# Kernel optimization log

Hardware: AMD Instinct MI355X
Metric: run time of the kernel (lower is better)

The kernel has to match this reference:

```python
import jax, jax.numpy as jnp
from jax import lax
import numpy as np


D_MODEL = 1024
BATCH = 16
SEQ = 2048
DEPTH = 1

CHUNK = 64
Q_BLOCK = 128
MLA_HEADS = 8
QK_NOPE_DIM = 64
QK_ROPE_DIM = 32
V_HEAD_DIM = 64
Q_LORA_RANK = 256
KV_LORA_RANK = 128
ATTN_WIDTH = MLA_HEADS * V_HEAD_DIM
CONV_WIDTH = D_MODEL - ATTN_WIDTH
CONV_GROUPS = 8
SHORT_CONV_K = 3
D_FF = 2816
FFN_CONV_K = 3
ROPE_THETA = 10000.0
RMS_EPS = 1e-6
LN_EPS = 1e-5
DEEPNORM_ALPHA = (2.0 * DEPTH) ** 0.25
DEEPNORM_BETA = (8.0 * DEPTH) ** -0.25
IN_PROJ_WIDTH = Q_LORA_RANK + KV_LORA_RANK + QK_ROPE_DIM + 3 * CONV_WIDTH


def layer_norm(x, g=None, b=None):
    xf = x.astype(jnp.float32)
    mu = jnp.mean(xf, axis=-1, keepdims=True)
    var = jnp.mean(jnp.square(xf - mu), axis=-1, keepdims=True)
    y = (xf - mu) * lax.rsqrt(var + LN_EPS)
    if g is not None:
        y = y * g.astype(jnp.float32) + b.astype(jnp.float32)
    return y.astype(x.dtype)


def rms_norm(x, g):
    xf = x.astype(jnp.float32)
    y = xf * lax.rsqrt(jnp.mean(jnp.square(xf), axis=-1, keepdims=True) + RMS_EPS)
    return (y * g.astype(jnp.float32)).astype(x.dtype)


def group_rms_norm(y, n_groups, g):
    B, S, W = y.shape
    yf = y.reshape(B, S, n_groups, W // n_groups).astype(jnp.float32)
    yf = yf * lax.rsqrt(jnp.mean(jnp.square(yf), axis=-1, keepdims=True) + RMS_EPS)
    return (yf.reshape(B, S, W) * g.astype(jnp.float32)).astype(y.dtype)


def rope_cos_sin(positions, dim, dtype):
    inv_freq = ROPE_THETA ** (-jnp.arange(0, dim, 2, dtype=jnp.float32) / dim)
    ang = positions.astype(jnp.float32)[..., None] * inv_freq
    return jnp.cos(ang).astype(dtype), jnp.sin(ang).astype(dtype)


def apply_rope(x, cos, sin):
    x1, x2 = jnp.split(x, 2, axis=-1)
    return jnp.concatenate([x1 * cos - x2 * sin, x2 * cos + x1 * sin], axis=-1)


def causal_dwconv(u, w, b):
    K = w.shape[0]
    S = u.shape[1]
    up = jnp.pad(u, ((0, 0), (K - 1, 0), (0, 0)))
    y = b
    for k in range(K):
        y = y + w[k] * up[:, k:k + S]
    return y


def chunk_causal_mla_attention(q_nope, q_rope, k_nope, k_rope, v):
    B, S, H, _ = q_nope.shape
    nb = S // Q_BLOCK
    scale = (QK_NOPE_DIM + QK_ROPE_DIM) ** -0.5
    key_chunk = jnp.arange(S) // CHUNK

    def to_blocks(t):
        return t.reshape((B, nb, Q_BLOCK) + t.shape[2:]).swapaxes(0, 1)

    def block(args):
        qn, qr, bi = args
        s = (jnp.einsum('bqhd,bkhd->bhqk', qn, k_nope)
             + jnp.einsum('bqhr,bkr->bhqk', qr, k_rope)).astype(jnp.float32) * scale
        q_chunk = (bi * Q_BLOCK + jnp.arange(Q_BLOCK)) // CHUNK
        allowed = key_chunk[None, :] <= q_chunk[:, None]
        s = jnp.where(allowed[None, None], s, -1e30)
        p = jax.nn.softmax(s, axis=-1).astype(v.dtype)
        return jnp.einsum('bhqk,bkhd->bqhd', p, v)

    out = lax.map(block, (to_blocks(q_nope), to_blocks(q_rope), jnp.arange(nb)))
    return out.swapaxes(0, 1).reshape(B, S, H * V_HEAD_DIM)


def hybrid_mixer(h, cos, sin, w_in, q_norm_g, w_q_up, kv_norm_g, w_kv_up,
                 conv_w, conv_b, out_norm_g, w_out):
    B, S, _ = h.shape
    proj = h @ w_in
    splits = np.cumsum([Q_LORA_RANK, KV_LORA_RANK, QK_ROPE_DIM, CONV_WIDTH, CONV_WIDTH]).tolist()
    c_q, c_kv, k_rope_raw, gate_b, gate_c, conv_v = jnp.split(proj, splits, axis=-1)

    q = (rms_norm(c_q, q_norm_g) @ w_q_up).reshape(B, S, MLA_HEADS, QK_NOPE_DIM + QK_ROPE_DIM)
    q_nope, q_rope = q[..., :QK_NOPE_DIM], q[..., QK_NOPE_DIM:]
    q_rope = apply_rope(q_rope, cos[:, :, None, :], sin[:, :, None, :])
    kv = (rms_norm(c_kv, kv_norm_g) @ w_kv_up).reshape(B, S, MLA_HEADS, QK_NOPE_DIM + V_HEAD_DIM)
    k_nope, v = kv[..., :QK_NOPE_DIM], kv[..., QK_NOPE_DIM:]
    k_rope = apply_rope(k_rope_raw, cos, sin)
    y_attn = chunk_causal_mla_attention(q_nope, q_rope, k_nope, k_rope, v)

    y_conv = gate_b * causal_dwconv(gate_c * conv_v, conv_w, conv_b)

    y = jnp.concatenate([group_rms_norm(y_attn, MLA_HEADS, out_norm_g[:ATTN_WIDTH]),
                         group_rms_norm(y_conv, CONV_GROUPS, out_norm_g[ATTN_WIDTH:])], axis=-1)
    return y @ w_out


def conv_ffn(h, w_up, ffn_conv_w, ffn_conv_b, w_down):
    u = causal_dwconv(h @ w_up, ffn_conv_w, ffn_conv_b)
    g, val = jnp.split(u, 2, axis=-1)
    return (jax.nn.silu(g) * val) @ w_down


def setup_inputs(seed: int = 0) -> dict:
    key = jax.random.key(seed)
    ks = jax.random.split(key, 24)
    L, D = DEPTH, D_MODEL

    def nrm(k, shape, scale):
        return jax.random.normal(k, shape, jnp.float32) * scale

    def gain(k, shape):
        return 1.0 + 0.02 * jax.random.normal(k, shape, jnp.float32)

    offsets = jax.random.randint(ks[2], (BATCH,), 0, 4096, dtype=jnp.int32)
    positions = offsets[:, None] + jnp.arange(SEQ, dtype=jnp.int32)[None, :]
    return {
        'x': nrm(ks[0], (BATCH, SEQ, D), 1.0),
        'c': nrm(ks[1], (BATCH, D), 1.0),
        'positions': positions,
        'w_ada': nrm(ks[3], (L, D, 6 * D), D ** -0.5),
        'b_ada': nrm(ks[4], (L, 6 * D), 0.02),
        'w_in': nrm(ks[5], (L, D, IN_PROJ_WIDTH), D ** -0.5),
        'q_norm_g': gain(ks[6], (L, Q_LORA_RANK)),
        'w_q_up': nrm(ks[7], (L, Q_LORA_RANK, MLA_HEADS * (QK_NOPE_DIM + QK_ROPE_DIM)), Q_LORA_RANK ** -0.5),
        'kv_norm_g': gain(ks[8], (L, KV_LORA_RANK)),
        'w_kv_up': nrm(ks[9], (L, KV_LORA_RANK, MLA_HEADS * (QK_NOPE_DIM + V_HEAD_DIM)), KV_LORA_RANK ** -0.5),
        'conv_w': nrm(ks[10], (L, SHORT_CONV_K, CONV_WIDTH), SHORT_CONV_K ** -0.5),
        'conv_b': nrm(ks[11], (L, CONV_WIDTH), 0.02),
        'out_norm_g': gain(ks[12], (L, D)),
        'w_out': nrm(ks[13], (L, D, D), D ** -0.5 * DEEPNORM_BETA),
        'ln1_g': gain(ks[14], (L, D)),
        'ln1_b': nrm(ks[15], (L, D), 0.02),
        'w_up': nrm(ks[16], (L, D, 2 * D_FF), D ** -0.5),
        'ffn_conv_w': nrm(ks[17], (L, FFN_CONV_K, 2 * D_FF), FFN_CONV_K ** -0.5),
        'ffn_conv_b': nrm(ks[18], (L, 2 * D_FF), 0.02),
        'w_down': nrm(ks[19], (L, D_FF, D), D_FF ** -0.5 * DEEPNORM_BETA),
        'ln2_g': gain(ks[20], (L, D)),
        'ln2_b': nrm(ks[21], (L, D), 0.02),
    }


def reference(x, c, positions, w_ada, b_ada, w_in, q_norm_g, w_q_up, kv_norm_g, w_kv_up,
              conv_w, conv_b, out_norm_g, w_out, ln1_g, ln1_b, w_up, ffn_conv_w, ffn_conv_b,
              w_down, ln2_g, ln2_b):
    cos, sin = rope_cos_sin(positions, QK_ROPE_DIM, x.dtype)
    c_act = jax.nn.silu(c)
    for l in range(DEPTH):
        mod = c_act @ w_ada[l] + b_ada[l]
        shift_m, scale_m, gate_m, shift_f, scale_f, gate_f = [m[:, None, :] for m in jnp.split(mod, 6, axis=-1)]
        h = layer_norm(x) * (1.0 + scale_m) + shift_m
        mix = hybrid_mixer(h, cos, sin, w_in[l], q_norm_g[l], w_q_up[l], kv_norm_g[l], w_kv_up[l],
                           conv_w[l], conv_b[l], out_norm_g[l], w_out[l])
        x = layer_norm(DEEPNORM_ALPHA * x + gate_m * mix, ln1_g[l], ln1_b[l])
        h = layer_norm(x) * (1.0 + scale_f) + shift_f
        ff = conv_ffn(h, w_up[l], ffn_conv_w[l], ffn_conv_b[l], w_down[l])
        x = layer_norm(DEEPNORM_ALPHA * x + gate_f * ff, ln2_g[l], ln2_b[l])
    return x
```

## Files before the change

kernel.hip:

```cpp
#include <hip/hip_runtime.h>
#include <cstdio>
#include <cstdint>

#define LAS __attribute__((address_space(3)))
#define GAS __attribute__((address_space(1)))
typedef unsigned short bf16_t;
typedef short bf16x8 __attribute__((ext_vector_type(8)));
typedef short s16x4 __attribute__((ext_vector_type(4)));
typedef float f32x4 __attribute__((ext_vector_type(4)));
typedef float f32x2 __attribute__((ext_vector_type(2)));
typedef float f32x16 __attribute__((ext_vector_type(16)));
typedef unsigned u32x4 __attribute__((ext_vector_type(4)));
typedef unsigned u32x2 __attribute__((ext_vector_type(2)));
typedef GAS unsigned gu32;

#ifndef MK_N_LAUNCHES
#define MK_N_LAUNCHES 1
#endif

constexpr int D = 1024, NB = 16, SEQ = 2048, T = NB * SEQ, NH = 8, DFF = 2816, UPW = 2 * DFF;
constexpr int PW = 2048;
constexpr int QW = 768, INW = 1952;
constexpr float ALPHA = 1.189207115002721f;
constexpr float QSCALE = 0.10206207261596575f * 1.4426950408889634f;
constexpr float LOG2E = 1.4426950408889634f;

constexpr size_t MiB = 1u << 20;
constexpr size_t WS_CTL = 0, CTL_ZERO_BYTES = 64 * 1024;
constexpr size_t WS_MOD = 1 * MiB;
constexpr size_t WS_ROPE = 2 * MiB;
constexpr size_t WS_SSQQ = 6 * MiB;
constexpr size_t WS_SSQKV = 6 * MiB + 512 * 1024;
constexpr size_t WS_WIN = 8 * MiB;
constexpr size_t WS_WQ = 12 * MiB;
constexpr size_t WS_WKV = 12 * MiB + 512 * 1024;
constexpr size_t WS_WOUT = 13 * MiB;
constexpr size_t WS_WUP = 15 * MiB;
constexpr size_t WS_WDN = 26 * MiB;
constexpr size_t WS_HB = 32 * MiB;
constexpr size_t WS_FF = 32 * MiB;
constexpr size_t WS_P = 96 * MiB;
constexpr size_t WS_MIX = 96 * MiB;
constexpr size_t WS_Q = 224 * MiB;
constexpr size_t WS_KN = 272 * MiB;
constexpr size_t WS_KR = 304 * MiB;
constexpr size_t WS_V = 306 * MiB;
constexpr size_t WS_Y = 338 * MiB;
constexpr size_t WS_X1 = 338 * MiB;
constexpr size_t WS_ACT = 96 * MiB;
constexpr size_t WS_E = 272 * MiB;
constexpr size_t WS_END = 402 * MiB;
constexpr int CW_BAR = 1024;

constexpr int RING_BYTES = 131072, LDSCTL_OFF = RING_BYTES, MISC_OFF = LDSCTL_OFF + 320, LDS_BYTES = 147456;

__device__ __forceinline__ unsigned cvt_pk_bf16(float lo, float hi) { unsigned r; asm volatile("v_cvt_pk_bf16_f32 %0, %1, %2" : "=v"(r) : "v"(lo), "v"(hi)); return r; }
__device__ __forceinline__ float bf_lo(unsigned u) { return __uint_as_float(u << 16); }
__device__ __forceinline__ float bf_hi(unsigned u) { return __uint_as_float(u & 0xffff0000u); }
__device__ __forceinline__ float fexp2(float x) { return __builtin_amdgcn_exp2f(x); }
__device__ __forceinline__ float frcp(float x) { return __builtin_amdgcn_rcpf(x); }
__device__ __forceinline__ float silu_f(float v) { return v * frcp(1.f + fexp2(-LOG2E * v)); }
__device__ __forceinline__ float wave_sum(float v) {
#pragma unroll
    for (int o = 1; o < 64; o <<= 1) v += __shfl_xor(v, o);
    return v;
}

namespace pg8 {
constexpr int BM = 256, BK = 64, HALF = 128, HTB = HALF * BK * 2, STAGE_BYTES = 8 * HTB, NXCD = 8, WGM = 8;
__host__ __device__ __forceinline__ int lds_byte(int r, int c) { const int st = (r >> 4) * 2 + (c >> 5), rr = r & 15, cc = c & 31, ob = rr * 64 + cc * 2; return st * 1024 + (ob ^ (((ob >> 9) & 1) << 5)); }
__host__ __device__ __forceinline__ void stage_rc(int b, int& R, int& C) { const int st = b / 1024, sb = b % 1024, swz = sb ^ (((sb >> 9) & 1) << 5); R = (st >> 1) * 16 + swz / 64; C = (st & 1) * 32 + (swz % 64) / 2; }
__host__ __device__ __forceinline__ int perm32(int rho) { const int n = rho >> 4, i = rho & 15; return 8 * (i >> 2) + 4 * n + (i & 3); }

struct Unit { int pm, pn; };
// ... 91 lines not shown
    }
    PG8_WAIT_V(0);
    if constexpr (!ALIGN_EPI) { if (wr == 0) PG8_BAR; }
    PG8_BAR;
#undef PG8_SA
#undef PG8_SB
#undef PG8_STAGE
#undef PG8_LDA
#undef PG8_LDB
#undef PG8_MMA
#undef PG8_WAIT_V
#undef PG8_WAIT_L
#undef PG8_BAR
#undef PG8_SCHED
}

typedef f32x4 Acc[2][2][4][2];

struct EpiStore { static constexpr bool HAS_PREFETCH = false;
    bf16_t* O; int ldc;
    __device__ __forceinline__ void operator()(const Acc& acc, const Unit& u, int wr, int wc, int fr, int fq) const {
        const int row0 = u.pm * BM + wr * 64 + fr, col0 = u.pn * BM + wc * 32 + 8 * fq;
#pragma unroll
        for (int ai = 0; ai < 2; ++ai)
#pragma unroll
            for (int m = 0; m < 4; ++m) { bf16_t* rowp = O + (size_t)(row0 + ai * HALF + m * 16) * ldc + col0;
#pragma unroll
                for (int bj = 0; bj < 2; ++bj) { const f32x4 v0 = acc[ai][bj][m][0], v1 = acc[ai][bj][m][1];
                    u32x4 w; w.x = cvt_pk_bf16(v0[0], v0[1]); w.y = cvt_pk_bf16(v0[2], v0[3]); w.z = cvt_pk_bf16(v1[0], v1[1]); w.w = cvt_pk_bf16(v1[2], v1[3]);
                    *(u32x4*)(rowp + bj * HALF) = w; } }
    }
};

struct EpiP { static constexpr bool HAS_PREFETCH = false;
    bf16_t* O; float* ssq_q; float* ssq_kv;
    __device__ __forceinline__ void operator()(const Acc& acc, const Unit& u, int wr, int wc, int fr, int fq) const {
        EpiStore st{O, PW}; st(acc, u, wr, wc, fr, fq);
        if (u.pn <= 1) {
            const int row0 = u.pm * BM + wr * 64 + fr; float* dst = (u.pn == 0) ? ssq_q : ssq_kv;
#pragma unroll
            for (int ai = 0; ai < 2; ++ai)
#pragma unroll
                for (int m = 0; m < 4; ++m) { float s = 0.f;
#pragma unroll
                    for (int n = 0; n < 2; ++n) { const f32x4 a = acc[ai][0][m][n]; s += (a[0] * a[0] + a[1] * a[1]) + (a[2] * a[2] + a[3] * a[3]); }
                    if (u.pn == 0) {
#pragma unroll
                        for (int n = 0; n < 2; ++n) { const f32x4 a = acc[ai][1][m][n]; s += (a[0] * a[0] + a[1] * a[1]) + (a[2] * a[2] + a[3] * a[3]); } }
                    s += __shfl_xor(s, 16); s += __shfl_xor(s, 32);
                    if (fq == 0) dst[(size_t)(row0 + ai * HALF + m * 16) * 4 + wc] = s; }
        }
    }
};

struct EpiQ { static constexpr bool HAS_PREFETCH = false;
    bf16_t* Q; const float* ssq; const float* rope;
    __device__ __forceinline__ void operator()(const Acc& acc, const Unit& u, int wr, int wc, int fr, int fq) const {
        const int row0 = u.pm * BM + wr * 64 + fr;
#pragma unroll
        for (int bj = 0; bj < 2; ++bj) { const int g = 8 * u.pn + 4 * bj + wc; const bool is_rope = (g % 3) == 2;
            bf16_t* qcol = Q + 32 * g;
            if (!is_rope) {
#pragma unroll
                for (int ai = 0; ai < 2; ++ai)
#pragma unroll
                    for (int m = 0; m < 4; ++m) { const int t = row0 + ai * HALF + m * 16;
                        const f32x4 sp = *(const f32x4*)(ssq + (size_t)t * 4);
                        const float f = rsqrtf(((sp[0] + sp[1]) + (sp[2] + sp[3])) * (1.f / 256.f) + 1e-6f) * QSCALE;
                        const f32x4 v0 = acc[ai][bj][m][0] * f, v1 = acc[ai][bj][m][1] * f;
                        u32x4 w; w.x = cvt_pk_bf16(v0[0], v0[1]); w.y = cvt_pk_bf16(v0[2], v0[3]); w.z = cvt_pk_bf16(v1[0], v1[1]); w.w = cvt_pk_bf16(v1[2], v1[3]);
                        *(u32x4*)(qcol + (size_t)t * QW + 8 * fq) = w;
                        if (m & 1) asm volatile("" ::: "memory"); }
            } else {
#pragma unroll
                for (int ai = 0; ai < 2; ++ai)
#pragma unroll
                    for (int m = 0; m < 4; ++m) { const int t = row0 + ai * HALF + m * 16;
                        const f32x4 sp = *(const f32x4*)(ssq + (size_t)t * 4);
                        const float f = rsqrtf(((sp[0] + sp[1]) + (sp[2] + sp[3])) * (1.f / 256.f) + 1e-6f) * QSCALE;
                        const f32x4 cs = *(const f32x4*)(rope + (size_t)t * 32 + 4 * fq), sn = *(const f32x4*)(rope + (size_t)t * 32 + 16 + 4 * fq);
                        const f32x4 a0 = acc[ai][bj][m][0], a1 = acc[ai][bj][m][1];
                        const f32x4 o1 = (a0 * cs - a1 * sn) * f, o2 = (a1 * cs + a0 * sn) * f;
                        u32x2 w1, w2; w1.x = cvt_pk_bf16(o1[0], o1[1]); w1.y = cvt_pk_bf16(o1[2], o1[3]); w2.x = cvt_pk_bf16(o2[0], o2[1]); w2.y = cvt_pk_bf16(o2[2], o2[3]);
                        *(u32x2*)(qcol + (size_t)t * QW + 4 * fq) = w1; *(u32x2*)(qcol + (size_t)t * QW + 16 + 4 * fq) = w2;
                        if (m & 1) asm volatile("" ::: "memory"); }
            } }
    }
};

struct EpiKV { static constexpr bool HAS_PREFETCH = false;
    bf16_t* KN; bf16_t* V; const float* ssq;
    __device__ __forceinline__ void operator()(const Acc& acc, const Unit& u, int wr, int wc, int fr, int fq) const {
        const int row0 = u.pm * BM + wr * 64 + fr; const int b = u.pm >> 3;
#pragma unroll
        for (int bj = 0; bj < 2; ++bj) { const int g = 8 * u.pn + 4 * bj + wc, head = g >> 2, part = g & 3;
            char* base = (part < 2) ? (char*)KN + (4 * part + fq) * 1024 + fr * 16 : (char*)V + (part - 2) * 4096 + fr * 64 + fq * 16;
            const int mstep = (part < 2) ? 256 : 1024;
            base += (size_t)(b * 8 + head) * 32 * 8192;
#pragma unroll
            for (int ai = 0; ai < 2; ++ai) { const int tile = (4 * u.pm + 2 * ai + wr) & 31;
#pragma unroll
                for (int m = 0; m < 4; ++m) { const int t = row0 + ai * HALF + m * 16;
                    const f32x4 sp = *(const f32x4*)(ssq + (size_t)t * 4);
                    const float f = rsqrtf(((sp[0] + sp[1]) + (sp[2] + sp[3])) * (1.f / 128.f) + 1e-6f);
                    const f32x4 v0 = acc[ai][bj][m][0] * f, v1 = acc[ai][bj][m][1] * f;
                    u32x4 w; w.x = cvt_pk_bf16(v0[0], v0[1]); w.y = cvt_pk_bf16(v0[2], v0[3]); w.z = cvt_pk_bf16(v1[0], v1[1]); w.w = cvt_pk_bf16(v1[2], v1[3]);
                    *(u32x4*)(base + (size_t)tile * 8192 + m * mstep) = w;
                    if (m & 1) asm volatile("" ::: "memory"); } } }
    }
};

template <int CTRL> __device__ __forceinline__ float dppf(float v) { return __builtin_bit_cast(float, __builtin_amdgcn_update_dpp(0, __builtin_bit_cast(int, v), CTRL, 0xf, 0xf, true)); }
template <int CTRL> __device__ __forceinline__ f32x4 dpp4(f32x4 v) { f32x4 r; r[0] = dppf<CTRL>(v[0]); r[1] = dppf<CTRL>(v[1]); r[2] = dppf<CTRL>(v[2]); r[3] = dppf<CTRL>(v[3]); return r; }

constexpr int CW_LDS = RING_BYTES + 1024;
struct EpiUp { static constexpr bool HAS_PREFETCH = true;
    bf16_t* ACT; float* E; const float* cw; const float* cb;
    __device__ __forceinline__ void prefetch(const Unit& u, int buf, LAS unsigned char* lds, int wid, int lane) const {
        if (wid < 4) { const float* base = (wid < 3) ? cw + (size_t)wid * UPW : cb;
            const float* src = base + 128 * u.pn + ((lane & 32) ? DFF : 0) + 4 * (lane & 31);
            __builtin_amdgcn_global_load_lds((const unsigned*)src, (LAS unsigned*)(lds + CW_LDS + buf * 4096 + wid * 1024), 16, 0, 0); }
    }
    __device__ __forceinline__ void run(const Acc& acc, const Unit& u, int wr, int wc, int fr, int fq, LAS unsigned char* lds, int buf) const {
        const int cl = 32 * wc + 8 * fq;
        const int cbase = 128 * u.pn + cl;
        const LAS float* wl = (const LAS float*)(lds + CW_LDS + buf * 4096) + cl;
        u32x2 res0[2][4];
#pragma unroll
        for (int n = 0; n < 2; ++n) { const int c0 = cbase + 4 * n;
            const f32x4 wg0 = *(const LAS f32x4*)(wl + 4 * n), wg1 = *(const LAS f32x4*)(wl + 256 + 4 * n), wg2 = *(const LAS f32x4*)(wl + 512 + 4 * n), bg = *(const LAS f32x4*)(wl + 768 + 4 * n);
            const f32x4 wv0 = *(const LAS f32x4*)(wl + 128 + 4 * n), wv1 = *(const LAS f32x4*)(wl + 384 + 4 * n), wv2 = *(const LAS f32x4*)(wl + 640 + 4 * n), bv = *(const LAS f32x4*)(wl + 896 + 4 * n);
#pragma unroll
            for (int ai = 0; ai < 2; ++ai) { f32x4 pg1 = {0.f, 0.f, 0.f, 0.f}, pg2 = pg1, pv1 = pg1, pv2 = pg1;
                const int blk = 4 * u.pm + 2 * ai + wr;
#pragma unroll
                for (int m = 0; m < 4; ++m) { const f32x4 gcur = acc[ai][0][m][n], vcur = acc[ai][1][m][n];
                    const f32x4 rg1 = dpp4<0x121>(gcur), rg2 = dpp4<0x122>(gcur), rv1 = dpp4<0x121>(vcur), rv2 = dpp4<0x122>(vcur);
                    const f32x4 g1 = (fr >= 1) ? rg1 : pg1, g2 = (fr >= 2) ? rg2 : pg2, v1 = (fr >= 1) ? rv1 : pv1, v2 = (fr >= 2) ? rv2 : pv2;
                    const f32x4 cg = bg + wg0 * g2 + wg1 * g1 + wg2 * gcur, cv = bv + wv0 * v2 + wv1 * v1 + wv2 * vcur;
                    f32x4 a; a[0] = silu_f(cg[0]) * cv[0]; a[1] = silu_f(cg[1]) * cv[1]; a[2] = silu_f(cg[2]) * cv[2]; a[3] = silu_f(cg[3]) * cv[3];
                    u32x2 w; w.x = cvt_pk_bf16(a[0], a[1]); w.y = cvt_pk_bf16(a[2], a[3]);
// ... 168 lines not shown
    if (threadIdx.x == 0) {
        unsigned* bar = b.bar;
        __builtin_amdgcn_s_waitcnt(0);
        unsigned nloc = b.st[0], nx = b.st[1];
        if (nloc == 0u) { xcd_barrier_complete(bar, b.x, nloc, nx); b.st[0] = nloc; b.st[1] = nx; }
        const unsigned old = xb_add(&bar[XB_XSUB(b.x)], 1u);
        const unsigned gen = old / nloc;
        if (old + 1u == (gen + 1u) * nloc) {
            __builtin_amdgcn_fence(__ATOMIC_RELEASE, "agent");
            asm volatile("s_waitcnt vmcnt(0)" ::: "memory");
            const unsigned og = xb_add(&bar[XB_TOP], 1u);
            const unsigned tg = og / nx;
            if (og + 1u == (tg + 1u) * nx) xb_add(&bar[XB_TOPGEN], 1u);
            else XB_SPIN(xb_ld(&bar[XB_TOPGEN]) == tg, bar);
            __builtin_amdgcn_fence(__ATOMIC_ACQUIRE, "agent");
            xb_add(&bar[XB_XGEN(b.x)], 1u);
            asm volatile("s_waitcnt vmcnt(0)" ::: "memory");
        } else {
            XB_SPIN(xb_ld(&bar[XB_XGEN(b.x)]) == gen, bar);
            __builtin_amdgcn_fence(__ATOMIC_ACQUIRE, "agent");
            asm volatile("s_waitcnt vmcnt(0)" ::: "memory");
        }
    }
    __syncthreads();
}

struct Args { const float* in[22]; const int* pos; float* out; unsigned char* ws; int ph_lo, ph_hi; };
__constant__ float c_invfreq[16] = {1.0f, 0.5623413251903491f, 0.31622776601683794f, 0.1778279410038923f, 0.1f, 0.05623413251903491f, 0.03162277660168379f, 0.01778279410038923f,
                                    0.01f, 0.005623413251903491f, 0.0031622776601683794f, 0.001778279410038923f, 0.001f, 0.0005623413251903491f, 0.00031622776601683794f, 0.0001778279410038923f};

__device__ __forceinline__ int colmap(int which, int s) {
    const int p = (s & ~31) + pg8::perm32(s & 31);
    switch (which) {
        case 0: return p < 416 ? p : (p < 512 ? -1 : p - 96);
        case 1: return ((s >> 5) % 3 == 2) ? s : p;
        case 4: { const int pn = s >> 8, bj = (s >> 7) & 1, wc = (s >> 5) & 3; return bj * DFF + 128 * pn + 32 * wc + pg8::perm32(s & 31); }
        default: return p;
    }
}
__device__ __forceinline__ void p0_transpose_item(const float* W, int ldw, int Ksrc, const float* kscale, bf16_t* WT, int Kdst, int which, LAS float* scr, int item, int nblk, int lane) {
    const int kb = item / nblk, nb = item % nblk, k0 = 64 * kb, s0 = 32 * nb;
    const int cm = colmap(which, s0 + (lane & 31));
    float tv[32];
#pragma unroll
    for (int i = 0; i < 32; ++i) { const int k = k0 + 2 * i + (lane >> 5); tv[i] = (cm >= 0 && k < Ksrc) ? W[(size_t)k * ldw + cm] : 0.f; }
    if (kscale) {
#pragma unroll
        for (int i = 0; i < 32; ++i) { const int k = k0 + 2 * i + (lane >> 5); if (k < Ksrc) tv[i] *= kscale[k]; } }
#pragma unroll
    for (int i = 0; i < 32; ++i) scr[(2 * i + (lane >> 5)) * 33 + (lane & 31)] = tv[i];
    asm volatile("s_waitcnt lgkmcnt(0)" ::: "memory");
    const int c = lane & 7;
#pragma unroll
    for (int j = 0; j < 4; ++j) { const int n = (lane >> 3) + 8 * j; const LAS float* s = scr + (8 * c) * 33 + n;
        u32x4 o; o.x = cvt_pk_bf16(s[0 * 33], s[1 * 33]); o.y = cvt_pk_bf16(s[2 * 33], s[3 * 33]); o.z = cvt_pk_bf16(s[4 * 33], s[5 * 33]); o.w = cvt_pk_bf16(s[6 * 33], s[7 * 33]);
        *(u32x4*)(WT + (size_t)(s0 + n) * Kdst + k0 + 8 * c) = o; }
    asm volatile("s_waitcnt lgkmcnt(0)" ::: "memory");
}

constexpr int N_PHASES = 11;
#define OPAQUE_LANE(name) int name##_t = (int)threadIdx.x; asm volatile("" : "+v"(name##_t)); const int name = name##_t & 63

__global__ void __launch_bounds__(512, 2) mk_fwd(Args args) {
    extern __shared__ __attribute__((aligned(16))) unsigned char lds_raw[];
    LAS unsigned char* lds = (LAS unsigned char*)lds_raw;
    volatile LAS unsigned* MISC = (volatile LAS unsigned*)(lds + MISC_OFF);
    const int tid = threadIdx.x, lane = tid & 63, wave = __builtin_amdgcn_readfirstlane(tid >> 6);
    const int G = gridDim.x; const int bx = blockIdx.x; const int vcu = (G % 8 == 0) ? (bx % 8) * (G / 8) + bx / 8 : bx;
    const int gw = vcu * 8 + wave, NGW = G * 8;
    unsigned char* ws = args.ws;
    const float* x = args.in[0]; const float* cvec = args.in[1]; const int* pos = args.pos;
    const float* w_ada = args.in[3]; const float* b_ada = args.in[4]; const float* w_in = args.in[5];
    const float* qg = args.in[6]; const float* w_qup = args.in[7]; const float* kvg = args.in[8]; const float* w_kvup = args.in[9];
    const float* conv_w = args.in[10]; const float* conv_b = args.in[11]; const float* ong = args.in[12]; const float* w_out = args.in[13];
    const float* ln1g = args.in[14]; const float* ln1b = args.in[15]; const float* w_up = args.in[16];
    const float* fcw = args.in[17]; const float* fcb = args.in[18]; const float* w_down = args.in[19];
    const float* ln2g = args.in[20]; const float* ln2b = args.in[21];
    float* out = args.out;
    float* MOD = (float*)(ws + WS_MOD); float* ROPE = (float*)(ws + WS_ROPE); float* SSQQ = (float*)(ws + WS_SSQQ); float* SSQKV = (float*)(ws + WS_SSQKV);
    bf16_t* WIN = (bf16_t*)(ws + WS_WIN); bf16_t* WQ = (bf16_t*)(ws + WS_WQ); bf16_t* WKV = (bf16_t*)(ws + WS_WKV); bf16_t* WOUT = (bf16_t*)(ws + WS_WOUT);
    bf16_t* WUP = (bf16_t*)(ws + WS_WUP); bf16_t* WDN = (bf16_t*)(ws + WS_WDN);
    bf16_t* HB = (bf16_t*)(ws + WS_HB); bf16_t* FF = (bf16_t*)(ws + WS_FF); bf16_t* P = (bf16_t*)(ws + WS_P); bf16_t* MIX = (bf16_t*)(ws + WS_MIX);
    bf16_t* Qb = (bf16_t*)(ws + WS_Q); bf16_t* KN = (bf16_t*)(ws + WS_KN); bf16_t* KR = (bf16_t*)(ws + WS_KR); bf16_t* Vb = (bf16_t*)(ws + WS_V);
    bf16_t* Y = (bf16_t*)(ws + WS_Y); bf16_t* X1 = (bf16_t*)(ws + WS_X1); bf16_t* ACT = (bf16_t*)(ws + WS_ACT); float* E = (float*)(ws + WS_E);

    for (int u = tid; u < (LDS_BYTES - LDSCTL_OFF) / 4; u += 512) ((LAS unsigned*)(lds + LDSCTL_OFF))[u] = 0u;
    __syncthreads();
    XcdBarrier bar; bar.bar = (unsigned*)(ws + WS_CTL) + CW_BAR; bar.x = 0; bar.st = nullptr;
    if (MK_N_LAUNCHES == 1) bar = xcd_barrier_post((unsigned*)(ws + WS_CTL) + CW_BAR, MISC + 8);
    const int lo = args.ph_lo, hi = args.ph_hi;
#ifndef PH_MASK
#define PH_MASK 0x7ff
#endif
#define IN(k) (((PH_MASK >> (k)) & 1) && lo <= (k) && (k) < hi)
#define SEAM(k) do { if (IN(k) && IN((k) + 1)) xcd_barrier(bar); } while (0)

    if (IN(0)) {
        OPAQUE_LANE(ln);
        if (bx < 192) {
            LAS float* cact = (LAS float*)lds; LAS float* part = (LAS float*)(lds + 65536);
            const int n0 = 32 * bx, c4 = tid & 7, kr = tid >> 3;
            f32x4 wv[16];
#pragma unroll
            for (int i = 0; i < 16; ++i) wv[i] = *(const f32x4*)(w_ada + (size_t)(kr + 64 * i) * 6144 + n0 + 4 * c4);
            for (int i = tid; i < 16 * 1024; i += 512) { const float v = cvec[i]; cact[i] = v * frcp(1.f + fexp2(-LOG2E * v)); }
            __syncthreads();
            f32x4 a[16];
#pragma unroll
            for (int b = 0; b < 16; ++b) a[b] = (f32x4){0.f, 0.f, 0.f, 0.f};
#pragma unroll
            for (int i = 0; i < 16; ++i) { const int k = kr + 64 * i;
#pragma unroll
                for (int b = 0; b < 16; ++b) a[b] += wv[i] * cact[b * 1024 + k];
                if ((i & 1) == 1) asm volatile("" ::: "memory"); }
#pragma unroll
            for (int b = 0; b < 16; ++b)
#pragma unroll
                for (int e = 0; e < 4; ++e) { float v = a[b][e]; v += __shfl_xor(v, 8); v += __shfl_xor(v, 16); v += __shfl_xor(v, 32); a[b][e] = v; }
            if (ln < 8) {
#pragma unroll
                for (int b = 0; b < 16; ++b) *(LAS f32x4*)(part + (wave * 16 + b) * 32 + 4 * c4) = a[b]; }
            __syncthreads();
            { const int b = tid >> 5, col = tid & 31; float s = 0.f;
#pragma unroll
              for (int w8 = 0; w8 < 8; ++w8) s += part[(w8 * 16 + b) * 32 + col];
              MOD[b * 6144 + n0 + col] = s + b_ada[n0 + col]; }
            __syncthreads();
        }
        for (int idx = gw * 64 + ln; idx < T * 16; idx += NGW * 64) { const int t = idx >> 4, i = idx & 15; const float ang = (float)pos[t] * c_invfreq[i];
            ROPE[(size_t)t * 32 + i] = cosf(ang); ROPE[(size_t)t * 32 + 16 + i] = sinf(ang); }
        LAS float* scr = (LAS float*)(lds + wave * 16384);
        constexpr int I0 = 16 * 64, I1 = 4 * 24, I2 = 4 * 32, I3 = 16 * 32, I4 = 16 * 176, I5 = 44 * 32, NIT = I0 + I1 + I2 + I3 + I4 + I5;
        for (int it = gw; it < NIT; it += NGW) {
            int r = it;
            if (r < I0) { p0_transpose_item(w_in, INW, D, nullptr, WIN, D, 0, scr, r, 64, ln); continue; } r -= I0;
            if (r < I1) { p0_transpose_item(w_qup, QW, 256, qg, WQ, 256, 1, scr, r, 24, ln); continue; } r -= I1;
            if (r < I2) { p0_transpose_item(w_kvup, 1024, 128, kvg, WKV, 256, 2, scr, r, 32, ln); continue; } r -= I2;
            if (r < I3) { p0_transpose_item(w_out, D, D, nullptr, WOUT, D, 3, scr, r, 32, ln); continue; } r -= I3;
            if (r < I4) { p0_transpose_item(w_up, UPW, D, nullptr, WUP, D, 4, scr, r, 176, ln); continue; } r -= I4;
            p0_transpose_item(w_down, D, DFF, nullptr, WDN, DFF, 5, scr, r, 32, ln);
        }
    }
    SEAM(0);
    if (IN(1)) {
        OPAQUE_LANE(ln);
        for (int row0 = gw * 16; row0 < T; row0 += NGW * 16) { const int b = row0 / SEQ; const float* mb = MOD + b * 6144;
            f32x4 sc[4], sh[4];
#pragma unroll
            for (int j = 0; j < 4; ++j) { const int col = 4 * ln + 256 * j; sh[j] = *(const f32x4*)(mb + col); sc[j] = *(const f32x4*)(mb + 1024 + col) + 1.f; }
            for (int rr = 0; rr < 16; ++rr) { const int t = row0 + rr; const float* xr = x + (size_t)t * D;
                f32x4 v[4]; float s = 0.f;
#pragma unroll
                for (int j = 0; j < 4; ++j) { v[j] = *(const f32x4*)(xr + 4 * ln + 256 * j); s += (v[j][0] + v[j][1]) + (v[j][2] + v[j][3]); }
                const float mean = wave_sum(s) * (1.f / D); float q = 0.f;
#pragma unroll
                for (int j = 0; j < 4; ++j) { v[j] = v[j] - mean; q += (v[j][0] * v[j][0] + v[j][1] * v[j][1]) + (v[j][2] * v[j][2] + v[j][3] * v[j][3]); }
                const float rstd = rsqrtf(wave_sum(q) * (1.f / D) + 1e-5f);
#pragma unroll
                for (int j = 0; j < 4; ++j) { const f32x4 o = v[j] * rstd * sc[j] + sh[j]; u32x2 w; w.x = cvt_pk_bf16(o[0], o[1]); w.y = cvt_pk_bf16(o[2], o[3]);
                    *(u32x2*)(HB + (size_t)t * D + 4 * ln + 256 * j) = w; } } }
    }
    SEAM(1);
    if (IN(2)) {
        pg8::Gemm g{HB, D, WIN, T, PW, D}; pg8::StaticOrder S; S.init(T, PW, G, bx);
        pg8::EpiP E1{P, SSQQ, SSQKV};
        pg8::gemm_phase<pg8::EpiP, true>(lds, g, S, E1);
    }
    SEAM(2);
    if (IN(3)) {
        OPAQUE_LANE(ln);
#ifndef P3_MASK
#define P3_MASK 15
#endif
        if (P3_MASK & 1) { pg8::Gemm g{P, PW, WQ, T, QW, 256}; pg8::StaticOrder S; S.init(T, QW, G, bx); pg8::EpiQ E2{Qb, SSQQ, ROPE}; pg8::gemm_phase<pg8::EpiQ, true>(lds, g, S, E2); }
        if (P3_MASK & 2) { pg8::Gemm g{P + 256, PW, WKV, T, 1024, 256}; pg8::StaticOrder S; S.init(T, 1024, G, bx); pg8::EpiKV E3{KN, Vb, SSQKV}; pg8::gemm_phase<pg8::EpiKV, true>(lds, g, S, E3); }
        if (P3_MASK & 4) for (int row0 = gw * 16; row0 < T; row0 += NGW * 16) {
            const int c0 = 8 * ln;
            float w0[8], w1[8], w2[8], cb8[8], gn[8];
#pragma unroll
            for (int e = 0; e < 8; ++e) { w0[e] = conv_w[c0 + e]; w1[e] = conv_w[512 + c0 + e]; w2[e] = conv_w[1024 + c0 + e]; cb8[e] = conv_b[c0 + e]; gn[e] = ong[512 + c0 + e]; }
            float um2[8], um1[8];
#pragma unroll
            for (int e = 0; e < 8; ++e) { um2[e] = 0.f; um1[e] = 0.f; }
            if ((row0 % SEQ) != 0) {
                const u32x4 a2 = *(const u32x4*)(P + (size_t)(row0 - 2) * PW + 1024 + c0), b2 = *(const u32x4*)(P + (size_t)(row0 - 2) * PW + 1536 + c0);
                const u32x4 a1 = *(const u32x4*)(P + (size_t)(row0 - 1) * PW + 1024 + c0), b1 = *(const u32x4*)(P + (size_t)(row0 - 1) * PW + 1536 + c0);
#pragma unroll
                for (int e = 0; e < 4; ++e) { um2[2 * e] = bf_lo(a2[e]) * bf_lo(b2[e]); um2[2 * e + 1] = bf_hi(a2[e]) * bf_hi(b2[e]); um1[2 * e] = bf_lo(a1[e]) * bf_lo(b1[e]); um1[2 * e + 1] = bf_hi(a1[e]) * bf_hi(b1[e]); }
            }
            for (int rr = 0; rr < 16; ++rr) { const int t = row0 + rr; const bf16_t* pr = P + (size_t)t * PW;
                const u32x4 gb = *(const u32x4*)(pr + 512 + c0), gc = *(const u32x4*)(pr + 1024 + c0), cv = *(const u32x4*)(pr + 1536 + c0);
                float u0[8], yv[8]; float ss = 0.f;
#pragma unroll
                for (int e = 0; e < 4; ++e) { u0[2 * e] = bf_lo(gc[e]) * bf_lo(cv[e]); u0[2 * e + 1] = bf_hi(gc[e]) * bf_hi(cv[e]); }
#pragma unroll
                for (int e = 0; e < 8; ++e) { const float gbe = (e & 1) ? bf_hi(gb[e >> 1]) : bf_lo(gb[e >> 1]);
                    yv[e] = gbe * (cb8[e] + w0[e] * um2[e] + w1[e] * um1[e] + w2[e] * u0[e]); ss += yv[e] * yv[e]; um2[e] = um1[e]; um1[e] = u0[e]; }
                ss += __shfl_xor(ss, 1); ss += __shfl_xor(ss, 2); ss += __shfl_xor(ss, 4);
                const float rs = rsqrtf(ss * (1.f / 64.f) + 1e-6f);
                u32x4 o; o.x = cvt_pk_bf16(yv[0] * rs * gn[0], yv[1] * rs * gn[1]); o.y = cvt_pk_bf16(yv[2] * rs * gn[2], yv[3] * rs * gn[3]);
                o.z = cvt_pk_bf16(yv[4] * rs * gn[4], yv[5] * rs * gn[5]); o.w = cvt_pk_bf16(yv[6] * rs * gn[6], yv[7] * rs * gn[7]);
                *(u32x4*)(Y + (size_t)t * D + 512 + c0) = o; }
        }
        if (P3_MASK & 8) for (int tl = gw; tl < NB * 32; tl += NGW) { const int t = tl * 64 + ln; const bf16_t* pr = P + (size_t)t * PW + 384;
            u32x4 raw[4];
#pragma unroll
            for (int e = 0; e < 4; ++e) raw[e] = *(const u32x4*)(pr + 8 * e);
            float xv[32];
#pragma unroll
            for (int e = 0; e < 16; ++e) { xv[2 * e] = bf_lo(raw[e >> 2][e & 3]); xv[2 * e + 1] = bf_hi(raw[e >> 2][e & 3]); }
            float cs[16], sn[16];
#pragma unroll
            for (int e = 0; e < 4; ++e) { const f32x4 c4 = *(const f32x4*)(ROPE + (size_t)t * 32 + 4 * e), s4 = *(const f32x4*)(ROPE + (size_t)t * 32 + 16 + 4 * e);
                cs[4 * e] = c4[0]; cs[4 * e + 1] = c4[1]; cs[4 * e + 2] = c4[2]; cs[4 * e + 3] = c4[3]; sn[4 * e] = s4[0]; sn[4 * e + 1] = s4[1]; sn[4 * e + 2] = s4[2]; sn[4 * e + 3] = s4[3]; }
            float ov[32];
#pragma unroll
            for (int i = 0; i < 16; ++i) { ov[i] = xv[i] * cs[i] - xv[16 + i] * sn[i]; ov[16 + i] = xv[16 + i] * cs[i] + xv[i] * sn[i]; }
            char* dst = (char*)KR + (size_t)tl * 4096 + ln * 16;
#pragma unroll
            for (int c = 0; c < 4; ++c) { u32x4 o; o.x = cvt_pk_bf16(ov[8 * c], ov[8 * c + 1]); o.y = cvt_pk_bf16(ov[8 * c + 2], ov[8 * c + 3]); o.z = cvt_pk_bf16(ov[8 * c + 4], ov[8 * c + 5]); o.w = cvt_pk_bf16(ov[8 * c + 6], ov[8 * c + 7]);
                *(u32x4*)(dst + c * 1024) = o; } }
    }
    SEAM(3);
    if (IN(4)) {
        att::attn_phase(vcu, G, Qb, KN, KR, Vb, Y, ong, lds);
    }
    SEAM(4);
    if (IN(5)) {
        pg8::Gemm g{Y, D, WOUT, T, D, D}; pg8::StaticOrder S; S.init(T, D, G, bx); pg8::EpiStore E4{MIX, D};
        pg8::gemm_phase<pg8::EpiStore, true>(lds, g, S, E4);
    }
    SEAM(5);
    if (IN(6)) {
        OPAQUE_LANE(ln);
        for (int row0 = gw * 16; row0 < T; row0 += NGW * 16) { const int b = row0 / SEQ; const float* mb = MOD + b * 6144;
            f32x4 gt[4], g1v[4], b1v[4], sc[4], sh[4];
#pragma unroll
            for (int j = 0; j < 4; ++j) { const int col = 4 * ln + 256 * j; gt[j] = *(const f32x4*)(mb + 2048 + col); g1v[j] = *(const f32x4*)(ln1g + col); b1v[j] = *(const f32x4*)(ln1b + col);
                sh[j] = *(const f32x4*)(mb + 3072 + col); sc[j] = *(const f32x4*)(mb + 4096 + col) + 1.f; }
            for (int rr = 0; rr < 16; ++rr) { const int t = row0 + rr;
                f32x4 v[4]; float s = 0.f;
#pragma unroll
                for (int j = 0; j < 4; ++j) { const int col = 4 * ln + 256 * j; const f32x4 xv = *(const f32x4*)(x + (size_t)t * D + col); const u32x2 mw = *(const u32x2*)(MIX + (size_t)t * D + col);
                    const f32x4 mx = {bf_lo(mw.x), bf_hi(mw.x), bf_lo(mw.y), bf_hi(mw.y)};
                    v[j] = xv * ALPHA + gt[j] * mx; s += (v[j][0] + v[j][1]) + (v[j][2] + v[j][3]); }
                float mean = wave_sum(s) * (1.f / D); float q = 0.f;
#pragma unroll
                for (int j = 0; j < 4; ++j) { v[j] = v[j] - mean; q += (v[j][0] * v[j][0] + v[j][1] * v[j][1]) + (v[j][2] * v[j][2] + v[j][3] * v[j][3]); }
                float rstd = rsqrtf(wave_sum(q) * (1.f / D) + 1e-5f);
                s = 0.f;
#pragma unroll
                for (int j = 0; j < 4; ++j) { v[j] = v[j] * rstd * g1v[j] + b1v[j]; u32x2 w; w.x = cvt_pk_bf16(v[j][0], v[j][1]); w.y = cvt_pk_bf16(v[j][2], v[j][3]); *(u32x2*)(X1 + (size_t)t * D + 4 * ln + 256 * j) = w; s += (v[j][0] + v[j][1]) + (v[j][2] + v[j][3]); }
                mean = wave_sum(s) * (1.f / D); q = 0.f;
#pragma unroll
// ... 83 lines not shown
```

Measured before the change: 1.105 ms.

## Fuse conv gate-value product into input-projection epilogue and shrink P buffer

The input projection GEMM epilogue now multiplies the gate-c and value column blocks and writes a single product buffer U, halving P's stored width. The short-conv pass reads U instead of two tensors, and the K-rope rotation is folded into that row loop rather than run as a separate pass. The weight-transpose work is moved after the first seam, and the per-row RMS factors and rope tables in the Q/KV epilogues are hoisted and batch-loaded. This cuts global memory traffic between phases, at the cost of a column remapping of the weights that must stay consistent, plus more registers held in the epilogues.

```diff
diff --git a/kernel.hip b/kernel.hip
--- a/kernel.hip
+++ b/kernel.hip
@@ -19,7 +19,8 @@
 #endif
 
 constexpr int D = 1024, NB = 16, SEQ = 2048, T = NB * SEQ, NH = 8, DFF = 2816, UPW = 2 * DFF;
-constexpr int PW = 2048;
+constexpr int PW = 1024;
+constexpr int G1N = 2048;
 constexpr int QW = 768, INW = 1952;
 constexpr float ALPHA = 1.189207115002721f;
 constexpr float QSCALE = 0.10206207261596575f * 1.4426950408889634f;
@@ -40,6 +41,7 @@
 constexpr size_t WS_HB = 32 * MiB;
 constexpr size_t WS_FF = 32 * MiB;
 constexpr size_t WS_P = 96 * MiB;
+constexpr size_t WS_U = 160 * MiB;
 constexpr size_t WS_MIX = 96 * MiB;
 constexpr size_t WS_Q = 224 * MiB;
 constexpr size_t WS_KN = 272 * MiB;
@@ -197,12 +199,23 @@
     }
 };
 
-struct EpiP { static constexpr bool HAS_PREFETCH = false;
-    bf16_t* O; float* ssq_q; float* ssq_kv;
+struct EpiP { static constexpr bool HAS_PREFETCH = false, AFTER_DRAIN = false;
+    bf16_t* O; bf16_t* U; float* ssq_q; float* ssq_kv;
     __device__ __forceinline__ void operator()(const Acc& acc, const Unit& u, int wr, int wc, int fr, int fq) const {
+        const int row0 = u.pm * BM + wr * 64 + fr;
+        if (u.pn >= 4) {
+            bf16_t* ucol = U + 128 * (u.pn - 4) + 32 * wc + 8 * fq;
+#pragma unroll
+            for (int ai = 0; ai < 2; ++ai)
+#pragma unroll
+                for (int m = 0; m < 4; ++m) { const f32x4 v0 = acc[ai][0][m][0] * acc[ai][1][m][0], v1 = acc[ai][0][m][1] * acc[ai][1][m][1];
+                    u32x4 w; w.x = cvt_pk_bf16(v0[0], v0[1]); w.y = cvt_pk_bf16(v0[2], v0[3]); w.z = cvt_pk_bf16(v1[0], v1[1]); w.w = cvt_pk_bf16(v1[2], v1[3]);
+                    *(u32x4*)(ucol + (size_t)(row0 + ai * HALF + m * 16) * 512) = w; }
+            return;
+        }
         EpiStore st{O, PW}; st(acc, u, wr, wc, fr, fq);
         if (u.pn <= 1) {
-            const int row0 = u.pm * BM + wr * 64 + fr; float* dst = (u.pn == 0) ? ssq_q : ssq_kv;
+            float* dst = (u.pn == 0) ? ssq_q : ssq_kv;
 #pragma unroll
             for (int ai = 0; ai < 2; ++ai)
 #pragma unroll
@@ -218,10 +231,20 @@
     }
 };
 
-struct EpiQ { static constexpr bool HAS_PREFETCH = false;
+struct EpiQ { static constexpr bool HAS_PREFETCH = false, AFTER_DRAIN = false;
     bf16_t* Q; const float* ssq; const float* rope;
     __device__ __forceinline__ void operator()(const Acc& acc, const Unit& u, int wr, int wc, int fr, int fq) const {
         const int row0 = u.pm * BM + wr * 64 + fr;
+        float f[2][4];
+        { f32x4 sp[2][4];
+#pragma unroll
+          for (int ai = 0; ai < 2; ++ai)
+#pragma unroll
+              for (int m = 0; m < 4; ++m) sp[ai][m] = *(const f32x4*)(ssq + (size_t)(row0 + ai * HALF + m * 16) * 4);
+#pragma unroll
+          for (int ai = 0; ai < 2; ++ai)
+#pragma unroll
+              for (int m = 0; m < 4; ++m) f[ai][m] = rsqrtf(((sp[ai][m][0] + sp[ai][m][1]) + (sp[ai][m][2] + sp[ai][m][3])) * (1.f / 256.f) + 1e-6f) * QSCALE; }
 #pragma unroll
         for (int bj = 0; bj < 2; ++bj) { const int g = 8 * u.pn + 4 * bj + wc; const bool is_rope = (g % 3) == 2;
             bf16_t* qcol = Q + 32 * g;
@@ -230,33 +253,39 @@
                 for (int ai = 0; ai < 2; ++ai)
 #pragma unroll
                     for (int m = 0; m < 4; ++m) { const int t = row0 + ai * HALF + m * 16;
-                        const f32x4 sp = *(const f32x4*)(ssq + (size_t)t * 4);
-                        const float f = rsqrtf(((sp[0] + sp[1]) + (sp[2] + sp[3])) * (1.f / 256.f) + 1e-6f) * QSCALE;
-                        const f32x4 v0 = acc[ai][bj][m][0] * f, v1 = acc[ai][bj][m][1] * f;
+                        const f32x4 v0 = acc[ai][bj][m][0] * f[ai][m], v1 = acc[ai][bj][m][1] * f[ai][m];
                         u32x4 w; w.x = cvt_pk_bf16(v0[0], v0[1]); w.y = cvt_pk_bf16(v0[2], v0[3]); w.z = cvt_pk_bf16(v1[0], v1[1]); w.w = cvt_pk_bf16(v1[2], v1[3]);
-                        *(u32x4*)(qcol + (size_t)t * QW + 8 * fq) = w;
-                        if (m & 1) asm volatile("" ::: "memory"); }
+                        *(u32x4*)(qcol + (size_t)t * QW + 8 * fq) = w; }
             } else {
 #pragma unroll
-                for (int ai = 0; ai < 2; ++ai)
+                for (int ai = 0; ai < 2; ++ai) { f32x4 cs[4], sn[4];
+#pragma unroll
+                    for (int m = 0; m < 4; ++m) { const int t = row0 + ai * HALF + m * 16; cs[m] = *(const f32x4*)(rope + (size_t)t * 32 + 4 * fq); sn[m] = *(const f32x4*)(rope + (size_t)t * 32 + 16 + 4 * fq); }
 #pragma unroll
                     for (int m = 0; m < 4; ++m) { const int t = row0 + ai * HALF + m * 16;
-                        const f32x4 sp = *(const f32x4*)(ssq + (size_t)t * 4);
-                        const float f = rsqrtf(((sp[0] + sp[1]) + (sp[2] + sp[3])) * (1.f / 256.f) + 1e-6f) * QSCALE;
-                        const f32x4 cs = *(const f32x4*)(rope + (size_t)t * 32 + 4 * fq), sn = *(const f32x4*)(rope + (size_t)t * 32 + 16 + 4 * fq);
                         const f32x4 a0 = acc[ai][bj][m][0], a1 = acc[ai][bj][m][1];
-                        const f32x4 o1 = (a0 * cs - a1 * sn) * f, o2 = (a1 * cs + a0 * sn) * f;
+                        const f32x4 o1 = (a0 * cs[m] - a1 * sn[m]) * f[ai][m], o2 = (a1 * cs[m] + a0 * sn[m]) * f[ai][m];
                         u32x2 w1, w2; w1.x = cvt_pk_bf16(o1[0], o1[1]); w1.y = cvt_pk_bf16(o1[2], o1[3]); w2.x = cvt_pk_bf16(o2[0], o2[1]); w2.y = cvt_pk_bf16(o2[2], o2[3]);
-                        *(u32x2*)(qcol + (size_t)t * QW + 4 * fq) = w1; *(u32x2*)(qcol + (size_t)t * QW + 16 + 4 * fq) = w2;
-                        if (m & 1) asm volatile("" ::: "memory"); }
+                        *(u32x2*)(qcol + (size_t)t * QW + 4 * fq) = w1; *(u32x2*)(qcol + (size_t)t * QW + 16 + 4 * fq) = w2; }
+                    asm volatile("" ::: "memory"); }
             } }
     }
 };
 
-struct EpiKV { static constexpr bool HAS_PREFETCH = false;
+struct EpiKV { static constexpr bool HAS_PREFETCH = false, AFTER_DRAIN = false;
     bf16_t* KN; bf16_t* V; const float* ssq;
     __device__ __forceinline__ void operator()(const Acc& acc, const Unit& u, int wr, int wc, int fr, int fq) const {
         const int row0 = u.pm * BM + wr * 64 + fr; const int b = u.pm >> 3;
+        float f[2][4];
+        { f32x4 sp[2][4];
+#pragma unroll
+          for (int ai = 0; ai < 2; ++ai)
+#pragma unroll
+              for (int m = 0; m < 4; ++m) sp[ai][m] = *(const f32x4*)(ssq + (size_t)(row0 + ai * HALF + m * 16) * 4);
+#pragma unroll
+          for (int ai = 0; ai < 2; ++ai)
+#pragma unroll
+              for (int m = 0; m < 4; ++m) f[ai][m] = rsqrtf(((sp[ai][m][0] + sp[ai][m][1]) + (sp[ai][m][2] + sp[ai][m][3])) * (1.f / 128.f) + 1e-6f); }
 #pragma unroll
         for (int bj = 0; bj < 2; ++bj) { const int g = 8 * u.pn + 4 * bj + wc, head = g >> 2, part = g & 3;
             char* base = (part < 2) ? (char*)KN + (4 * part + fq) * 1024 + fr * 16 : (char*)V + (part - 2) * 4096 + fr * 64 + fq * 16;
@@ -265,13 +294,10 @@
 #pragma unroll
             for (int ai = 0; ai < 2; ++ai) { const int tile = (4 * u.pm + 2 * ai + wr) & 31;
 #pragma unroll
-                for (int m = 0; m < 4; ++m) { const int t = row0 + ai * HALF + m * 16;
-                    const f32x4 sp = *(const f32x4*)(ssq + (size_t)t * 4);
-                    const float f = rsqrtf(((sp[0] + sp[1]) + (sp[2] + sp[3])) * (1.f / 128.f) + 1e-6f);
-                    const f32x4 v0 = acc[ai][bj][m][0] * f, v1 = acc[ai][bj][m][1] * f;
+                for (int m = 0; m < 4; ++m) {
+                    const f32x4 v0 = acc[ai][bj][m][0] * f[ai][m], v1 = acc[ai][bj][m][1] * f[ai][m];
                     u32x4 w; w.x = cvt_pk_bf16(v0[0], v0[1]); w.y = cvt_pk_bf16(v0[2], v0[3]); w.z = cvt_pk_bf16(v1[0], v1[1]); w.w = cvt_pk_bf16(v1[2], v1[3]);
-                    *(u32x4*)(base + (size_t)tile * 8192 + m * mstep) = w;
-                    if (m & 1) asm volatile("" ::: "memory"); } } }
+                    *(u32x4*)(base + (size_t)tile * 8192 + m * mstep) = w; } } }
     }
 };
 
@@ -506,7 +532,8 @@
 __device__ __forceinline__ int colmap(int which, int s) {
     const int p = (s & ~31) + pg8::perm32(s & 31);
     switch (which) {
-        case 0: return p < 416 ? p : (p < 512 ? -1 : p - 96);
+        case 0: { if (s < 1024) return p < 416 ? p : (p < 512 ? -1 : p - 96);
+                  const int bj = (s >> 7) & 1, ch = 128 * ((s >> 8) - 4) + 32 * ((s >> 5) & 3) + pg8::perm32(s & 31); return (bj ? 1440 : 928) + ch; }
         case 1: return ((s >> 5) % 3 == 2) ? s : p;
         case 4: { const int pn = s >> 8, bj = (s >> 7) & 1, wc = (s >> 5) & 3; return bj * DFF + 128 * pn + 32 * wc + pg8::perm32(s & 31); }
         default: return p;
@@ -555,7 +582,7 @@
     bf16_t* WIN = (bf16_t*)(ws + WS_WIN); bf16_t* WQ = (bf16_t*)(ws + WS_WQ); bf16_t* WKV = (bf16_t*)(ws + WS_WKV); bf16_t* WOUT = (bf16_t*)(ws + WS_WOUT);
     bf16_t* WUP = (bf16_t*)(ws + WS_WUP); bf16_t* WDN = (bf16_t*)(ws + WS_WDN);
     bf16_t* HB = (bf16_t*)(ws + WS_HB); bf16_t* FF = (bf16_t*)(ws + WS_FF); bf16_t* P = (bf16_t*)(ws + WS_P); bf16_t* MIX = (bf16_t*)(ws + WS_MIX);
-    bf16_t* Qb = (bf16_t*)(ws + WS_Q); bf16_t* KN = (bf16_t*)(ws + WS_KN); bf16_t* KR = (bf16_t*)(ws + WS_KR); bf16_t* Vb = (bf16_t*)(ws + WS_V);
+    bf16_t* U = (bf16_t*)(ws + WS_U); bf16_t* Qb = (bf16_t*)(ws + WS_Q); bf16_t* KN = (bf16_t*)(ws + WS_KN); bf16_t* KR = (bf16_t*)(ws + WS_KR); bf16_t* Vb = (bf16_t*)(ws + WS_V);
     bf16_t* Y = (bf16_t*)(ws + WS_Y); bf16_t* X1 = (bf16_t*)(ws + WS_X1); bf16_t* ACT = (bf16_t*)(ws + WS_ACT); float* E = (float*)(ws + WS_E);
 
     for (int u = tid; u < (LDS_BYTES - LDSCTL_OFF) / 4; u += 512) ((LAS unsigned*)(lds + LDSCTL_OFF))[u] = 0u;
@@ -603,6 +630,11 @@
         }
         for (int idx = gw * 64 + ln; idx < T * 16; idx += NGW * 64) { const int t = idx >> 4, i = idx & 15; const float ang = (float)pos[t] * c_invfreq[i];
             ROPE[(size_t)t * 32 + i] = cosf(ang); ROPE[(size_t)t * 32 + 16 + i] = sinf(ang); }
+    }
+    SEAM(0);
+    if (IN(1)) {
+        OPAQUE_LANE(ln);
+        {
         LAS float* scr = (LAS float*)(lds + wave * 16384);
         constexpr int I0 = 16 * 64, I1 = 4 * 24, I2 = 4 * 32, I3 = 16 * 32, I4 = 16 * 176, I5 = 44 * 32, NIT = I0 + I1 + I2 + I3 + I4 + I5;
         for (int it = gw; it < NIT; it += NGW) {
@@ -614,10 +646,7 @@
             if (r < I4) { p0_transpose_item(w_up, UPW, D, nullptr, WUP, D, 4, scr, r, 176, ln); continue; } r -= I4;
             p0_transpose_item(w_down, D, DFF, nullptr, WDN, DFF, 5, scr, r, 32, ln);
         }
-    }
-    SEAM(0);
-    if (IN(1)) {
-        OPAQUE_LANE(ln);
+            }
         for (int row0 = gw * 16; row0 < T; row0 += NGW * 16) { const int b = row0 / SEQ; const float* mb = MOD + b * 6144;
             f32x4 sc[4], sh[4];
 #pragma unroll
@@ -636,8 +665,8 @@
     }
     SEAM(1);
     if (IN(2)) {
-        pg8::Gemm g{HB, D, WIN, T, PW, D}; pg8::StaticOrder S; S.init(T, PW, G, bx);
-        pg8::EpiP E1{P, SSQQ, SSQKV};
+        pg8::Gemm g{HB, D, WIN, T, G1N, D}; pg8::StaticOrder S; S.init(T, G1N, G, bx);
+        pg8::EpiP E1{P, U, SSQQ, SSQKV};
         pg8::gemm_phase<pg8::EpiP, true>(lds, g, S, E1);
     }
     SEAM(2);
@@ -649,6 +678,16 @@
         if (P3_MASK & 1) { pg8::Gemm g{P, PW, WQ, T, QW, 256}; pg8::StaticOrder S; S.init(T, QW, G, bx); pg8::EpiQ E2{Qb, SSQQ, ROPE}; pg8::gemm_phase<pg8::EpiQ, true>(lds, g, S, E2); }
         if (P3_MASK & 2) { pg8::Gemm g{P + 256, PW, WKV, T, 1024, 256}; pg8::StaticOrder S; S.init(T, 1024, G, bx); pg8::EpiKV E3{KN, Vb, SSQKV}; pg8::gemm_phase<pg8::EpiKV, true>(lds, g, S, E3); }
         if (P3_MASK & 4) for (int row0 = gw * 16; row0 < T; row0 += NGW * 16) {
+            { const int t = row0 + (ln >> 2), c = ln & 3, i0 = 8 * (c & 1); const bf16_t* pr = P + (size_t)t * PW + 384;
+              const u32x4 r1 = *(const u32x4*)(pr + i0), r2 = *(const u32x4*)(pr + 16 + i0);
+              const f32x4 ca = *(const f32x4*)(ROPE + (size_t)t * 32 + i0), cb = *(const f32x4*)(ROPE + (size_t)t * 32 + i0 + 4), sa = *(const f32x4*)(ROPE + (size_t)t * 32 + 16 + i0), sb = *(const f32x4*)(ROPE + (size_t)t * 32 + 16 + i0 + 4);
+              float ov[8];
+#pragma unroll
+              for (int e = 0; e < 8; ++e) { const float x1 = (e & 1) ? bf_hi(r1[e >> 1]) : bf_lo(r1[e >> 1]), x2 = (e & 1) ? bf_hi(r2[e >> 1]) : bf_lo(r2[e >> 1]);
+                  const float cs = (e < 4) ? ca[e & 3] : cb[e & 3], sn = (e < 4) ? sa[e & 3] : sb[e & 3];
+                  ov[e] = (c < 2) ? x1 * cs - x2 * sn : x2 * cs + x1 * sn; }
+              u32x4 o; o.x = cvt_pk_bf16(ov[0], ov[1]); o.y = cvt_pk_bf16(ov[2], ov[3]); o.z = cvt_pk_bf16(ov[4], ov[5]); o.w = cvt_pk_bf16(ov[6], ov[7]);
+              *(u32x4*)((char*)KR + (size_t)(t >> 6) * 4096 + c * 1024 + (t & 63) * 16) = o; }
             const int c0 = 8 * ln;
             float w0[8], w1[8], w2[8], cb8[8], gn[8];
 #pragma unroll
@@ -657,16 +696,15 @@
 #pragma unroll
             for (int e = 0; e < 8; ++e) { um2[e] = 0.f; um1[e] = 0.f; }
             if ((row0 % SEQ) != 0) {
-                const u32x4 a2 = *(const u32x4*)(P + (size_t)(row0 - 2) * PW + 1024 + c0), b2 = *(const u32x4*)(P + (size_t)(row0 - 2) * PW + 1536 + c0);
-                const u32x4 a1 = *(const u32x4*)(P + (size_t)(row0 - 1) * PW + 1024 + c0), b1 = *(const u32x4*)(P + (size_t)(row0 - 1) * PW + 1536 + c0);
-#pragma unroll
-                for (int e = 0; e < 4; ++e) { um2[2 * e] = bf_lo(a2[e]) * bf_lo(b2[e]); um2[2 * e + 1] = bf_hi(a2[e]) * bf_hi(b2[e]); um1[2 * e] = bf_lo(a1[e]) * bf_lo(b1[e]); um1[2 * e + 1] = bf_hi(a1[e]) * bf_hi(b1[e]); }
+                const u32x4 a2 = *(const u32x4*)(U + (size_t)(row0 - 2) * 512 + c0), a1 = *(const u32x4*)(U + (size_t)(row0 - 1) * 512 + c0);
+#pragma unroll
+                for (int e = 0; e < 4; ++e) { um2[2 * e] = bf_lo(a2[e]); um2[2 * e + 1] = bf_hi(a2[e]); um1[2 * e] = bf_lo(a1[e]); um1[2 * e + 1] = bf_hi(a1[e]); }
             }
-            for (int rr = 0; rr < 16; ++rr) { const int t = row0 + rr; const bf16_t* pr = P + (size_t)t * PW;
-                const u32x4 gb = *(const u32x4*)(pr + 512 + c0), gc = *(const u32x4*)(pr + 1024 + c0), cv = *(const u32x4*)(pr + 1536 + c0);
+            for (int rr = 0; rr < 16; ++rr) { const int t = row0 + rr;
+                const u32x4 gb = *(const u32x4*)(P + (size_t)t * PW + 512 + c0), uu = *(const u32x4*)(U + (size_t)t * 512 + c0);
                 float u0[8], yv[8]; float ss = 0.f;
 #pragma unroll
-                for (int e = 0; e < 4; ++e) { u0[2 * e] = bf_lo(gc[e]) * bf_lo(cv[e]); u0[2 * e + 1] = bf_hi(gc[e]) * bf_hi(cv[e]); }
+                for (int e = 0; e < 4; ++e) { u0[2 * e] = bf_lo(uu[e]); u0[2 * e + 1] = bf_hi(uu[e]); }
 #pragma unroll
                 for (int e = 0; e < 8; ++e) { const float gbe = (e & 1) ? bf_hi(gb[e >> 1]) : bf_lo(gb[e >> 1]);
                     yv[e] = gbe * (cb8[e] + w0[e] * um2[e] + w1[e] * um1[e] + w2[e] * u0[e]); ss += yv[e] * yv[e]; um2[e] = um1[e]; um1[e] = u0[e]; }
@@ -676,24 +714,6 @@
                 o.z = cvt_pk_bf16(yv[4] * rs * gn[4], yv[5] * rs * gn[5]); o.w = cvt_pk_bf16(yv[6] * rs * gn[6], yv[7] * rs * gn[7]);
                 *(u32x4*)(Y + (size_t)t * D + 512 + c0) = o; }
         }
-        if (P3_MASK & 8) for (int tl = gw; tl < NB * 32; tl += NGW) { const int t = tl * 64 + ln; const bf16_t* pr = P + (size_t)t * PW + 384;
-            u32x4 raw[4];
-#pragma unroll
-            for (int e = 0; e < 4; ++e) raw[e] = *(const u32x4*)(pr + 8 * e);
-            float xv[32];
-#pragma unroll
-            for (int e = 0; e < 16; ++e) { xv[2 * e] = bf_lo(raw[e >> 2][e & 3]); xv[2 * e + 1] = bf_hi(raw[e >> 2][e & 3]); }
-            float cs[16], sn[16];
-#pragma unroll
-            for (int e = 0; e < 4; ++e) { const f32x4 c4 = *(const f32x4*)(ROPE + (size_t)t * 32 + 4 * e), s4 = *(const f32x4*)(ROPE + (size_t)t * 32 + 16 + 4 * e);
-                cs[4 * e] = c4[0]; cs[4 * e + 1] = c4[1]; cs[4 * e + 2] = c4[2]; cs[4 * e + 3] = c4[3]; sn[4 * e] = s4[0]; sn[4 * e + 1] = s4[1]; sn[4 * e + 2] = s4[2]; sn[4 * e + 3] = s4[3]; }
-            float ov[32];
-#pragma unroll
-            for (int i = 0; i < 16; ++i) { ov[i] = xv[i] * cs[i] - xv[16 + i] * sn[i]; ov[16 + i] = xv[16 + i] * cs[i] + xv[i] * sn[i]; }
-            char* dst = (char*)KR + (size_t)tl * 4096 + ln * 16;
-#pragma unroll
-            for (int c = 0; c < 4; ++c) { u32x4 o; o.x = cvt_pk_bf16(ov[8 * c], ov[8 * c + 1]); o.y = cvt_pk_bf16(ov[8 * c + 2], ov[8 * c + 3]); o.z = cvt_pk_bf16(ov[8 * c + 4], ov[8 * c + 5]); o.w = cvt_pk_bf16(ov[8 * c + 6], ov[8 * c + 7]);
-                *(u32x4*)(dst + c * 1024) = o; } }
     }
     SEAM(3);
     if (IN(4)) {
```

Result: no change. 1.092 ms (-1.2%).
